# Performance work log

Hardware: AMD Instinct MI355X
Metric: run time of the kernel (lower is better)

## Reference

```python
"""Hybrid chunk-causal streaming-encoder trunk: DEPTH residual layers.

Even layers: one combined input projection feeds two parallel head groups
  A = gated short convolution (LFM2 style, width-3 causal depthwise conv) and
  B = multi-head latent attention (DeepSeek-V3 style, low-rank q / kv, decoupled
      rotary key) with the block-causal chunk mask.
  Each group also gets a SiLU gate path; the gated outputs are concatenated and
  sent through one output projection.
Odd layers: Conformer convolution module (pointwise GLU -> causal depthwise
  conv width 31 -> LayerNorm over channels -> swish -> pointwise), with a SiLU
  gate path.
Every layer: sandwich RMSNorm (pre and post), adaLN shift/scale/gate from the
per-sequence conditioning vector c.

Inputs: x (BATCH, SEQ, D_MODEL) f32, c (BATCH, D_MODEL) f32,
        positions (BATCH, SEQ) int32, plus parameters.
Output: (BATCH, SEQ, D_MODEL).
"""
import jax, jax.numpy as jnp
from jax import lax
import numpy as np

D_MODEL = 1024
BATCH = 4
SEQ = 4096
DEPTH = 4

CHUNK = 64
Q_BLOCK = 128
SC_WIDTH = 512
SC_KERNEL = 3
MLA_HEADS = 8
QK_NOPE = 64
QK_ROPE = 32
V_HEAD = 64
Q_LORA = 256
KV_LORA = 128
MLA_WIDTH = MLA_HEADS * V_HEAD
ROPE_THETA = 10000.0
CONF_WIDTH = D_MODEL
CONF_KERNEL = 31
EVEN_SPLITS = (SC_WIDTH, SC_WIDTH, SC_WIDTH, SC_WIDTH, Q_LORA, KV_LORA, QK_ROPE, MLA_WIDTH)
EVEN_IN = sum(EVEN_SPLITS)
ODD_IN = 3 * CONF_WIDTH
N_EVEN = (DEPTH + 1) // 2
N_ODD = DEPTH // 2
EPS = 1e-6


def rms_norm(x, g):
    xf = x.astype(jnp.float32)
    y = xf * lax.rsqrt(jnp.mean(xf * xf, axis=-1, keepdims=True) + EPS)
    return (y * g.astype(jnp.float32)).astype(x.dtype)


def layer_norm(x, g, b):
    xf = x.astype(jnp.float32)
    mu = jnp.mean(xf, axis=-1, keepdims=True)
    var = jnp.mean(jnp.square(xf - mu), axis=-1, keepdims=True)
    y = (xf - mu) * lax.rsqrt(var + EPS)
    return (y * g.astype(jnp.float32) + b.astype(jnp.float32)).astype(x.dtype)


def split_cols(z, sizes):
    idx = np.cumsum(sizes)[:-1].tolist()
    return jnp.split(z, idx, axis=-1)


def causal_depthwise_conv(u, w, b):
    k, ch = w.shape
    y = lax.conv_general_dilated(u, w[:, None, :].astype(u.dtype), window_strides=(1,),
                                 padding=[(k - 1, 0)], dimension_numbers=('NWC', 'WIO', 'NWC'),
                                 feature_group_count=ch)
    return y + b.astype(u.dtype)


def rope_tables(positions):
    inv_freq = 1.0 / (ROPE_THETA ** (jnp.arange(0, QK_ROPE, 2, dtype=jnp.float32) / QK_ROPE))
    ang = positions.astype(jnp.float32)[..., None] * inv_freq
    return jnp.cos(ang), jnp.sin(ang)


def apply_rope(t, cos, sin):
    tf = t.astype(jnp.float32)
    t1, t2 = jnp.split(tf, 2, axis=-1)
    return jnp.concatenate([t1 * cos - t2 * sin, t2 * cos + t1 * sin], axis=-1).astype(t.dtype)


def block_causal_attention(q, k, v):
    b, h, s, dqk = q.shape
    nb = s // Q_BLOCK
    scale = 1.0 / np.sqrt(dqk)
    k_chunk = jnp.arange(s) // CHUNK
    qb = q.reshape(b, h, nb, Q_BLOCK, dqk).transpose(2, 0, 1, 3, 4)

    def one_block(args):
        q_blk, blk = args
        scores = jnp.einsum('bhqd,bhkd->bhqk', q_blk, k, preferred_element_type=jnp.float32) * scale
        q_chunk = (blk * Q_BLOCK + jnp.arange(Q_BLOCK)) // CHUNK
        allowed = k_chunk[None, :] <= q_chunk[:, None]
        scores = jnp.where(allowed, scores, jnp.finfo(jnp.float32).min)
        p = jax.nn.softmax(scores, axis=-1)
        return jnp.einsum('bhqk,bhkd->bhqd', p.astype(v.dtype), v)

    out = lax.map(one_block, (qb, jnp.arange(nb)))
    return out.transpose(1, 0, 3, 2, 4).reshape(b, s, h * v.shape[-1])


def even_mixer(h, cos, sin, w_in, sc_conv_w, sc_conv_b, q_norm_g, kv_norm_g, w_uq, w_ukv, w_out):
    bsz, s, _ = h.shape
    z = h @ w_in
    a_b, a_c, a_x, a_gate, c_q, c_kv, k_rope_raw, b_gate = split_cols(z, EVEN_SPLITS)
    y_a = a_b * causal_depthwise_conv(a_c * a_x, sc_conv_w, sc_conv_b)
    y_a = y_a * jax.nn.silu(a_gate)
    q = (rms_norm(c_q, q_norm_g) @ w_uq).reshape(bsz, s, MLA_HEADS, QK_NOPE + QK_ROPE)
    q_nope, q_rope = q[..., :QK_NOPE], q[..., QK_NOPE:]
    q_rope = apply_rope(q_rope, cos[:, :, None, :], sin[:, :, None, :])
    kv = (rms_norm(c_kv, kv_norm_g) @ w_ukv).reshape(bsz, s, MLA_HEADS, QK_NOPE + V_HEAD)
    k_nope, v = kv[..., :QK_NOPE], kv[..., QK_NOPE:]
    k_rope = apply_rope(k_rope_raw, cos, sin)
    k_rope = jnp.broadcast_to(k_rope[:, :, None, :], (bsz, s, MLA_HEADS, QK_ROPE))
    q_full = jnp.concatenate([q_nope, q_rope], axis=-1).transpose(0, 2, 1, 3)
    k_full = jnp.concatenate([k_nope, k_rope], axis=-1).transpose(0, 2, 1, 3)
    y_b = block_causal_attention(q_full, k_full, v.transpose(0, 2, 1, 3))
    y_b = y_b * jax.nn.silu(b_gate)
    return jnp.concatenate([y_a, y_b], axis=-1) @ w_out


def odd_mixer(h, w_in, conv_w, conv_b, ln_g, ln_b, w_out):
    z = h @ w_in
    val, glu_gate, silu_gate = jnp.split(z, 3, axis=-1)
    u = val * jax.nn.sigmoid(glu_gate)
    u = causal_depthwise_conv(u, conv_w, conv_b)
    u = jax.nn.silu(layer_norm(u, ln_g, ln_b))
    return (u * jax.nn.silu(silu_gate)) @ w_out


def setup_inputs(seed: int = 0) -> dict:
    key = jax.random.key(seed)
    ks = iter(jax.random.split(key, 32))

    def nrm(shape, scale):
        return jax.random.normal(next(ks), shape, jnp.float32) * scale

    d = D_MODEL
    return {
        'x': nrm((BATCH, SEQ, d), 1.0),
        'c': nrm((BATCH, d), 1.0),
        'positions': (jax.random.randint(next(ks), (BATCH, 1), 0, 4096, dtype=jnp.int32)
                      + jnp.arange(SEQ, dtype=jnp.int32)[None, :]),
        'ada_w': nrm((DEPTH, d, 3 * d), 0.5 * d ** -0.5),
        'ada_b': nrm((DEPTH, 3 * d), 0.1),
        'pre_norm_g': 1.0 + nrm((DEPTH, d), 0.05),
        'post_norm_g': 1.0 + nrm((DEPTH, d), 0.05),
        'even_w_in': nrm((N_EVEN, d, EVEN_IN), d ** -0.5),
        'even_sc_conv_w': nrm((N_EVEN, SC_KERNEL, SC_WIDTH), SC_KERNEL ** -0.5),
        'even_sc_conv_b': nrm((N_EVEN, SC_WIDTH), 0.01),
        'even_q_norm_g': 1.0 + nrm((N_EVEN, Q_LORA), 0.05),
        'even_kv_norm_g': 1.0 + nrm((N_EVEN, KV_LORA), 0.05),
        'even_w_uq': nrm((N_EVEN, Q_LORA, MLA_HEADS * (QK_NOPE + QK_ROPE)), Q_LORA ** -0.5),
        'even_w_ukv': nrm((N_EVEN, KV_LORA, MLA_HEADS * (QK_NOPE + V_HEAD)), KV_LORA ** -0.5),
        'even_w_out': nrm((N_EVEN, SC_WIDTH + MLA_WIDTH, d), (SC_WIDTH + MLA_WIDTH) ** -0.5),
        'odd_w_in': nrm((N_ODD, d, ODD_IN), d ** -0.5),
        'odd_conv_w': nrm((N_ODD, CONF_KERNEL, CONF_WIDTH), CONF_KERNEL ** -0.5),
        'odd_conv_b': nrm((N_ODD, CONF_WIDTH), 0.01),
        'odd_ln_g': 1.0 + nrm((N_ODD, CONF_WIDTH), 0.05),
        'odd_ln_b': nrm((N_ODD, CONF_WIDTH), 0.01),
        'odd_w_out': nrm((N_ODD, CONF_WIDTH, d), CONF_WIDTH ** -0.5),
    }


def reference(x, c, positions, ada_w, ada_b, pre_norm_g, post_norm_g,
              even_w_in, even_sc_conv_w, even_sc_conv_b, even_q_norm_g, even_kv_norm_g,
              even_w_uq, even_w_ukv, even_w_out,
              odd_w_in, odd_conv_w, odd_conv_b, odd_ln_g, odd_ln_b, odd_w_out):
    cos, sin = rope_tables(positions)
    c_act = jax.nn.silu(c)
    for layer in range(DEPTH):
        mod = c_act @ ada_w[layer] + ada_b[layer]
        shift, scale, gate = jnp.split(mod, 3, axis=-1)
        h = rms_norm(x, pre_norm_g[layer]) * (1.0 + scale[:, None, :]) + shift[:, None, :]
        i = layer // 2
        if layer % 2 == 0:
            y = even_mixer(h, cos, sin, even_w_in[i], even_sc_conv_w[i], even_sc_conv_b[i],
                           even_q_norm_g[i], even_kv_norm_g[i], even_w_uq[i], even_w_ukv[i],
                           even_w_out[i])
        else:
            y = odd_mixer(h, odd_w_in[i], odd_conv_w[i], odd_conv_b[i], odd_ln_g[i],
                          odd_ln_b[i], odd_w_out[i])
        x = x + gate[:, None, :] * rms_norm(y, post_norm_g[layer])
    return x
```

## Files before the change

### kernel.hip

```cpp
#include <hip/hip_runtime.h>
#include <hip/hip_cooperative_groups.h>
#include <cstdio>
#include <cstdint>
namespace cg = cooperative_groups;

#ifndef MK_ONE_LAUNCH
#define MK_ONE_LAUNCH 1
#endif
#ifndef REP_P0
#define REP_P0 1
#endif
#ifndef REP_NORM0
#define REP_NORM0 1
#endif
#ifndef REP_GIN
#define REP_GIN 1
#endif
#ifndef REP_E2
#define REP_E2 1
#endif
#ifndef REP_ATT
#define REP_ATT 1
#endif
#ifndef REP_GOUT
// ... 396 lines not shown
    for (int r = 0; r < 16; ++r) p1[r] = fmaf(p1[r], C, mnC);
#pragma unroll
    for (int r = 0; r < 16; ++r) p0[r] = __builtin_amdgcn_exp2f(p0[r]);
}
__device__ __forceinline__ void finishSM(f32x16& p0, f32x16& p1, float alpha, float& l_reg, bf16x8& pa0, bf16x8& pa1, bf16x8& pa2, bf16x8& pa3) {
#pragma unroll
    for (int r = 0; r < 16; ++r) p1[r] = __builtin_amdgcn_exp2f(p1[r]);
    float ps = 0;
#pragma unroll
    for (int r = 0; r < 16; ++r) ps += p0[r];
#pragma unroll
    for (int r = 0; r < 16; ++r) ps += p1[r];
    { auto rr = __builtin_amdgcn_permlane32_swap(__float_as_uint(ps), __float_as_uint(ps), false, false);
      ps = __uint_as_float(rr[0]) + __uint_as_float(rr[1]); }
    l_reg = l_reg * alpha + ps;
#define PK4(P, BASE, OUT) do { unsigned a0 = cvtpk(P[BASE + 0], P[BASE + 1]), a1 = cvtpk(P[BASE + 2], P[BASE + 3]);   \
    unsigned b0 = cvtpk(P[BASE + 4], P[BASE + 5]), b1 = cvtpk(P[BASE + 6], P[BASE + 7]);                              \
    auto r0 = __builtin_amdgcn_permlane32_swap(a0, b0, false, false); auto r1 = __builtin_amdgcn_permlane32_swap(a1, b1, false, false); \
    u32x4 w = {r0[0], r1[0], r0[1], r1[1]}; OUT = *reinterpret_cast<bf16x8*>(&w); } while (0)
    PK4(p0, 0, pa0); PK4(p0, 8, pa1); PK4(p1, 0, pa2); PK4(p1, 8, pa3);
#undef PK4
}
__device__ __forceinline__ void qkt(f32x16& p0, f32x16& p1, const char* Ks, const bf16x8* qr, int r32, int hi, bool active) {
    if (active) {
        p0 = f32x16{}; p1 = f32x16{};
#pragma unroll
        for (int d0 = 0; d0 < 6; ++d0) { const int cb = (d0 * 16 + hi * 8) * 2;
            const bf16x8 b0 = *reinterpret_cast<const bf16x8*>(Ks + KSWZ(r32, cb));
            const bf16x8 b1 = *reinterpret_cast<const bf16x8*>(Ks + KSWZ(32 + r32, cb));
            p0 = __builtin_amdgcn_mfma_f32_32x32x16_bf16(b0, qr[d0], p0, 0, 0, 0);
            p1 = __builtin_amdgcn_mfma_f32_32x32x16_bf16(b1, qr[d0], p1, 0, 0, 0); }
    } else {
#pragma unroll
        for (int r = 0; r < 16; ++r) { p0[r] = -1e30f; p1[r] = -1e30f; }
    }
}
__device__ __forceinline__ int v_st(int k, int c) { const int kk = (k & ~0xC) | ((k & 4) << 1) | ((k & 8) >> 1); return ((kk >> 3) * 2 + (c >> 5)) * 512 + ((kk & 7) * 32 + (c & 31)) * 2; }
__device__ __forceinline__ int v_rd_base(int lane) { return ((lane & 3) << 3) | (((lane >> 2) & 3) << 6) | (((lane >> 4) & 1) << 5) | (((lane >> 5) & 1) << 8); }
constexpr int v_rd_off(int d0, int ks, int half) { return d0 * 512 + ks * 2048 + half * 1024; }
template <int OFF> __device__ __forceinline__ s16x4 tr_read(int vb) {
    s16x4 r; asm volatile("ds_read_b64_tr_b16 %0, %1 offset:%2" : "=&v"(r) : "v"(vb), "i"(OFF) : "memory"); return r;
}
template <int D0> __device__ __forceinline__ void pv_one(f32x16& od, int vb, bf16x8 pa0, bf16x8 pa1, bf16x8 pa2, bf16x8 pa3) {
    const s16x4 l0 = tr_read<v_rd_off(D0, 0, 0)>(vb), h0 = tr_read<v_rd_off(D0, 0, 1)>(vb), l1 = tr_read<v_rd_off(D0, 1, 0)>(vb), h1 = tr_read<v_rd_off(D0, 1, 1)>(vb);
    const s16x4 l2 = tr_read<v_rd_off(D0, 2, 0)>(vb), h2 = tr_read<v_rd_off(D0, 2, 1)>(vb), l3 = tr_read<v_rd_off(D0, 3, 0)>(vb), h3 = tr_read<v_rd_off(D0, 3, 1)>(vb);
    asm volatile("s_waitcnt lgkmcnt(0)" ::: "memory"); SBAR();
#define PK(L, H) (bf16x8){L[0], L[1], L[2], L[3], H[0], H[1], H[2], H[3]}
    od = __builtin_amdgcn_mfma_f32_32x32x16_bf16(pa0, PK(l0, h0), od, 0, 0, 0);
    od = __builtin_amdgcn_mfma_f32_32x32x16_bf16(pa1, PK(l1, h1), od, 0, 0, 0);
    od = __builtin_amdgcn_mfma_f32_32x32x16_bf16(pa2, PK(l2, h2), od, 0, 0, 0);
    od = __builtin_amdgcn_mfma_f32_32x32x16_bf16(pa3, PK(l3, h3), od, 0, 0, 0);
#undef PK
}
__device__ __forceinline__ void pv_d0(f32x16* o, int vb, bf16x8 pa0, bf16x8 pa1, bf16x8 pa2, bf16x8 pa3) {
    pv_one<0>(o[0], vb, pa0, pa1, pa2, pa3); pv_one<1>(o[1], vb, pa0, pa1, pa2, pa3);
}

__device__ __forceinline__ void attn_unit(int b, int h, int qb, const bf16* __restrict__ Q, const bf16* __restrict__ KV, const bf16* __restrict__ KR,
                                          const bf16* __restrict__ Z, bf16* __restrict__ CAT, const float* __restrict__ cosT, const float* __restrict__ sinT, char* lds, int wave_s) {
    const int tid = opaque_tid(wave_s), wid = tid >> 6, lane = tid & 63, r32 = lane & 31, hi = lane >> 5;
    char* V_lds = lds; char* K_lds = lds + 2 * SHM_V;
    float* ws = (float*)(lds + 2 * SHM_V + 2 * SHM_K) + wid * 64; float* li_l = ws; float* al_l = ws + 32;
    float m_reg = -1e30f, l_reg = 0; f32x16 o[2] = {}; bf16x8 qr[6];
    const long rowbase = (long)b * SEQ; const int q0 = qb * 256;
    const bf16* Qw = Q + (rowbase + q0 + wid * 32 + r32) * 768 + h * 96 + hi * 8;
#pragma unroll
    for (int d0 = 0; d0 < 6; ++d0) qr[d0] = *reinterpret_cast<const bf16x8*>(Qw + d0 * 16);
    {
        const size_t qrow = (size_t)(rowbase + q0 + wid * 32 + r32);
        const f32x4 c0 = *(const f32x4*)(cosT + qrow * 16 + 8 * hi), c1 = *(const f32x4*)(cosT + qrow * 16 + 8 * hi + 4);
        const f32x4 s0 = *(const f32x4*)(sinT + qrow * 16 + 8 * hi), s1 = *(const f32x4*)(sinT + qrow * 16 + 8 * hi + 4);
        const u32x4 t1w = __builtin_bit_cast(u32x4, qr[4]), t2w = __builtin_bit_cast(u32x4, qr[5]); u32x4 o1, o2;
#pragma unroll
        for (int q = 0; q < 4; ++q) { const float cl = q < 2 ? c0[2 * q] : c1[2 * q - 4], ch = q < 2 ? c0[2 * q + 1] : c1[2 * q - 3];
            const float sl = q < 2 ? s0[2 * q] : s1[2 * q - 4], sh = q < 2 ? s0[2 * q + 1] : s1[2 * q - 3];
            const float a_lo = bflo(t1w[q]), a_hi = bfhi(t1w[q]), b_lo = bflo(t2w[q]), b_hi = bfhi(t2w[q]);
            o1[q] = cvtpk(a_lo * cl - b_lo * sl, a_hi * ch - b_hi * sh); o2[q] = cvtpk(b_lo * cl + a_lo * sl, b_hi * ch + a_hi * sh); }
        qr[4] = __builtin_bit_cast(bf16x8, o1); qr[5] = __builtin_bit_cast(bf16x8, o2);
    }
    const int sr = tid >> 3, sc = (tid & 7) * 8, sr2 = (tid & 255) >> 2, sc2 = (tid & 3) * 8;
    const int vst = v_st(sr, sc), kst = KSWZ(sr, sc * 2), kst2 = KSWZ(sr2, (64 + sc2) * 2);
    const bf16* kvsrc = KV + (rowbase + sr) * 1024 + h * 128 + sc;
    const bf16* krsrc = KR + (rowbase + sr2) * 32 + sc2;
    const int vb0 = (int)(uintptr_t)V_lds + v_rd_base(lane);
    struct { bf16x8 kn, vv, kr; } sr_[2];
#define SLOAD(i, k0) do { sr_[i].kn = *reinterpret_cast<const bf16x8*>(kvsrc + (long)(k0) * 1024); sr_[i].vv = *reinterpret_cast<const bf16x8*>(kvsrc + (long)(k0) * 1024 + 64); \
    sr_[i].kr = *reinterpret_cast<const bf16x8*>(krsrc + (long)(k0) * 32); } while (0)
#define SWRITE(bb, i) do { *(bf16x8*)(V_lds + (bb) * SHM_V + vst) = sr_[i].vv; *(bf16x8*)(K_lds + (bb) * SHM_K + kst) = sr_[i].kn; *(bf16x8*)(K_lds + (bb) * SHM_K + kst2) = sr_[i].kr; } while (0)
#define SWAIT() asm volatile("s_waitcnt vmcnt(3)" ::: "memory")
#define RESC(a) do { if (__any((a) < 1.f)) { if (hi == 0) al_l[r32] = (a); asm volatile("s_waitcnt lgkmcnt(0)" ::: "memory"); \
    _Pragma("unroll") for (int d = 0; d < 2; ++d) _Pragma("unroll") for (int r = 0; r < 16; ++r) o[d][r] *= al_l[crow(r, hi)]; } } while (0)
    f32x16 pA0, pA1, pB0, pB1; float mnA, mnB, alA, alB; bf16x8 pa0, pa1, pa2, pa3;
    const int NT = q0 / 64 + 4, jmax = q0 / 64 + (wid >> 1);
    SLOAD(0, 0); asm volatile("s_waitcnt vmcnt(0)" ::: "memory"); SWRITE(0, 0); __syncthreads();
    qkt(pA0, pA1, K_lds, qr, r32, hi, true); partialSM(pA0, pA1, m_reg, mnA, alA);
    SLOAD(1, 64); if (2 < NT) SLOAD(0, 128);
    SWAIT(); SWRITE(1, 1); __syncthreads();
    for (int j = 1; j + 1 < NT; j += 2) {
        SBAR(); qkt(pB0, pB1, K_lds + SHM_K, qr, r32, hi, j <= jmax);
        finishSM(pA0, pA1, alA, l_reg, pa0, pa1, pa2, pa3); SBAR();
        SLOAD(1, (j + 2) * 64); SBAR();
        pv_d0(o, vb0, pa0, pa1, pa2, pa3); partialSM(pB0, pB1, m_reg, mnB, alB);
        __syncthreads(); SWAIT(); SWRITE(0, 0);
        RESC(alB); __syncthreads();
        SBAR(); qkt(pA0, pA1, K_lds, qr, r32, hi, j + 1 <= jmax);
        finishSM(pB0, pB1, alB, l_reg, pa0, pa1, pa2, pa3); SBAR();
        if (j + 3 < NT) SLOAD(0, (j + 3) * 64); SBAR();
        pv_d0(o, vb0 + SHM_V, pa0, pa1, pa2, pa3); partialSM(pA0, pA1, m_reg, mnA, alA);
        __syncthreads(); SWAIT(); SWRITE(1, 1);
        RESC(alA); __syncthreads();
    }
    SBAR(); qkt(pB0, pB1, K_lds + SHM_K, qr, r32, hi, NT - 1 <= jmax);
    finishSM(pA0, pA1, alA, l_reg, pa0, pa1, pa2, pa3); SBAR();
    pv_d0(o, vb0, pa0, pa1, pa2, pa3); partialSM(pB0, pB1, m_reg, mnB, alB);
    __syncthreads(); RESC(alB);
    finishSM(pB0, pB1, alB, l_reg, pa0, pa1, pa2, pa3); SBAR();
    pv_d0(o, vb0 + SHM_V, pa0, pa1, pa2, pa3);
    if (hi == 0) li_l[r32] = l_reg; asm volatile("s_waitcnt lgkmcnt(0)" ::: "memory");
    float rli[16];
#pragma unroll
    for (int r = 0; r < 16; ++r) rli[r] = __builtin_amdgcn_rcpf(li_l[crow(r, hi)]);
    const long orow0 = rowbase + q0 + wid * 32;
#pragma unroll
    for (int r = 0; r < 16; ++r) { const long row = orow0 + crow(r, hi);
#pragma unroll
        for (int d0 = 0; d0 < 2; ++d0) { const float gz = bflo((unsigned)Z[row * ZLD + COL_BG + h * 64 + d0 * 32 + r32]);
            const float v = o[d0][r] * rli[r] * siluf_(gz);
            CAT[row * 1024 + 512 + h * 64 + d0 * 32 + r32] = (bf16)(cvtpk(v, v) & 0xffffu); } }
    __syncthreads();
#undef SLOAD
#undef SWRITE
#undef SWAIT
#undef RESC
}
#undef SBAR
}

struct Args {
    const float* x; const float* c; const int* pos; const float* ada_w; const float* ada_b; const float* pre_g; const float* post_g;
    const float* e_win; const float* e_scw; const float* e_scb; const float* e_qg; const float* e_kvg; const float* e_wuq; const float* e_wukv; const float* e_wout;
    const float* o_win; const float* o_cw; const float* o_cb; const float* o_lng; const float* o_lnb; const float* o_wout;
    float* out; unsigned char* ws; int ph_lo, ph_hi;
};

__device__ __forceinline__ void tr_item(const float* __restrict__ W, int N, const float* __restrict__ gk, bf16* __restrict__ WT, int ldt, int dst_row0, float* scr, int k0, int n0, int lane) {
#pragma unroll 8
    for (int i = 0; i < 32; ++i) { const int kk = 2 * i + (lane >> 5); float v = W[(size_t)(k0 + kk) * N + n0 + (lane & 31)]; if (gk) v *= gk[k0 + kk]; scr[kk * 33 + (lane & 31)] = v; }
    asm volatile("s_waitcnt lgkmcnt(0)" ::: "memory");
    const int c = lane & 7;
#pragma unroll
    for (int j = 0; j < 4; ++j) { const int n = (lane >> 3) + 8 * j; const float* s = scr + (8 * c) * 33 + n;
        u32x4 o; o.x = cvtpk(s[0 * 33], s[1 * 33]); o.y = cvtpk(s[2 * 33], s[3 * 33]); o.z = cvtpk(s[4 * 33], s[5 * 33]); o.w = cvtpk(s[6 * 33], s[7 * 33]);
        *(u32x4*)(WT + (size_t)(dst_row0 + n) * ldt + k0 + 8 * c) = o; }
    asm volatile("s_waitcnt lgkmcnt(0)" ::: "memory");
}

__device__ __forceinline__ void p0_phase(const Args& a, char* lds, int G, int wave_s) {
    const int tid = opaque_tid(wave_s), lane = tid & 63, wave = wave_s;
    unsigned char* ws = a.ws;
    {
        float* cact = (float*)lds; float* part = (float*)(lds + 16384); float* mod = (float*)(ws + WS_MOD);
        for (int task = blockIdx.x; task < 192; task += G) {
            const int l = task / 48, n0 = (task % 48) * 64;
            for (int i = tid; i < 4096; i += 512) { const float v = a.c[i]; cact[i] = siluf_(v); }
            __syncthreads();
            const float* W = a.ada_w + (size_t)l * 1024 * 3072 + n0 + lane; const int k0 = wave * 128;
            float a0 = 0.f, a1 = 0.f, a2 = 0.f, a3 = 0.f;
#pragma unroll 8
            for (int k = 0; k < 128; ++k) { const float w = W[(size_t)(k0 + k) * 3072]; a0 += cact[k0 + k] * w; a1 += cact[1024 + k0 + k] * w; a2 += cact[2048 + k0 + k] * w; a3 += cact[3072 + k0 + k] * w; }
            part[(wave * 4 + 0) * 64 + lane] = a0; part[(wave * 4 + 1) * 64 + lane] = a1; part[(wave * 4 + 2) * 64 + lane] = a2; part[(wave * 4 + 3) * 64 + lane] = a3;
            __syncthreads();
            if (tid < 256) { const int b = tid >> 6, j = tid & 63; float s = 0.f;
#pragma unroll
                for (int w = 0; w < 8; ++w) s += part[(w * 4 + b) * 64 + j];
                mod[(size_t)(l * 4 + b) * 3072 + n0 + j] = s + a.ada_b[l * 3072 + n0 + j]; }
            __syncthreads();
        }
    }
    {
        float* scr = (float*)(lds + wave * 16384);
        const int gw = blockIdx.x * 8 + wave, NGW = G * 8;
        constexpr int I_EW = 16 * 93, I_UQ = 4 * 24, I_UKV = 2 * 32, I_WO = 16 * 32, I_OW = 16 * 96;
        constexpr int NITEMS = 2 * (I_EW + I_UQ + I_UKV + I_WO + I_OW + I_WO);
        for (int it = gw; it < NITEMS; it += NGW) {
            int r = it;
            if (r < 2 * I_EW) { const int li = r / I_EW, rr = r % I_EW, kb = rr / 93, nb = rr % 93;
                tr_item(a.e_win + (size_t)li * 1024 * EVEN_IN, EVEN_IN, nullptr, (bf16*)(ws + WS_EWIN) + (size_t)li * 3072 * 1024, 1024, 32 * nb, scr, 64 * kb, 32 * nb, lane); continue; } r -= 2 * I_EW;
            if (r < 2 * I_OW) { const int li = r / I_OW, rr = r % I_OW, kb = rr / 96, nb = rr % 96; const int n0 = 32 * nb;
                int drow; if (n0 < 2048) { const int part = n0 >> 10, ch = n0 & 1023; drow = 256 * (ch >> 7) + 128 * part + (ch & 127); } else drow = n0;
                tr_item(a.o_win + (size_t)li * 1024 * 3072, 3072, nullptr, (bf16*)(ws + WS_OWIN) + (size_t)li * 3072 * 1024, 1024, drow, scr, 64 * kb, n0, lane); continue; } r -= 2 * I_OW;
            if (r < 2 * I_WO) { const int li = r / I_WO, rr = r % I_WO, kb = rr / 32, nb = rr % 32;
                tr_item(a.e_wout + (size_t)li * 1024 * 1024, 1024, nullptr, (bf16*)(ws + WS_EWOUT) + (size_t)li * 1024 * 1024, 1024, 32 * nb, scr, 64 * kb, 32 * nb, lane); continue; } r -= 2 * I_WO;
            if (r < 2 * I_WO) { const int li = r / I_WO, rr = r % I_WO, kb = rr / 32, nb = rr % 32;
                tr_item(a.o_wout + (size_t)li * 1024 * 1024, 1024, nullptr, (bf16*)(ws + WS_OWOUT) + (size_t)li * 1024 * 1024, 1024, 32 * nb, scr, 64 * kb, 32 * nb, lane); continue; } r -= 2 * I_WO;
            if (r < 2 * I_UQ) { const int li = r / I_UQ, rr = r % I_UQ, kb = rr / 24, nb = rr % 24;
                tr_item(a.e_wuq + (size_t)li * 256 * 768, 768, a.e_qg + li * 256, (bf16*)(ws + WS_WUQ) + (size_t)li * 768 * 256, 256, 32 * nb, scr, 64 * kb, 32 * nb, lane); continue; } r -= 2 * I_UQ;
            { const int li = r / I_UKV, rr = r % I_UKV, kb = rr / 32, nb = rr % 32;
                tr_item(a.e_wukv + (size_t)li * 128 * 1024, 1024, a.e_kvg + li * 128, (bf16*)(ws + WS_WUKV) + (size_t)li * 1024 * 128, 128, 32 * nb, scr, 64 * kb, 32 * nb, lane); }
        }
    }
    {
        const int gt = blockIdx.x * 512 + tid, NGT = G * 512;
        for (int e = gt; e < 2 * 96 * 128; e += NGT) { const int li = e / (96 * 128), rr = e % (96 * 128);
            *(u32x4*)((bf16*)(ws + WS_EWIN) + (size_t)li * 3072 * 1024 + (size_t)EVEN_IN * 1024 + (size_t)rr * 8) = (u32x4){0u, 0u, 0u, 0u}; }
        float* cosT = (float*)(ws + WS_COS); float* sinT = (float*)(ws + WS_SIN);
        for (int e = gt; e < M * 16; e += NGT) { const int m = e >> 4, i = e & 15;
            const float inv_freq = 1.0f / powf(10000.0f, (float)(2 * i) * (1.0f / 32.0f));
            const float x = (float)a.pos[m] * inv_freq;
            const float n = rintf(x * 0.15915494309189535f);
            float r = fmaf(-n, 6.28125f, x); r = fmaf(-n, 1.9353071795864769e-3f, r);
            cosT[e] = cosf(r); sinT[e] = sinf(r); }
    }
}

template <bool HAS_POST, bool HAS_PRE>
__device__ __forceinline__ void norm_phase(const float* __restrict__ xin, float* __restrict__ xout, bf16* Hb, const float* mod_prev, const float* postg, const float* mod_next, const float* preg,
                                           int G, int wave_s) {
    const int tid = opaque_tid(wave_s), lane = tid & 63, wave = wave_s;
    const int gw = blockIdx.x * 8 + wave, NGW = G * 8;
    for (int ch = gw; ch < M / 8; ch += NGW) {
        const int row0 = ch * 8, b = row0 / SEQ;
        f32x4 GA[4], PB[4], SH[4];
#pragma unroll
        for (int j = 0; j < 4; ++j) { const int c = 4 * lane + 256 * j;
            if (HAS_POST) { GA[j] = *(const f32x4*)(mod_prev + (size_t)b * 3072 + 2048 + c) * *(const f32x4*)(postg + c); }
            if (HAS_PRE) { PB[j] = *(const f32x4*)(preg + c) * (*(const f32x4*)(mod_next + (size_t)b * 3072 + 1024 + c) + 1.0f); SH[j] = *(const f32x4*)(mod_next + (size_t)b * 3072 + c); } }
#pragma unroll 2
        for (int rr = 0; rr < 8; ++rr) { const size_t row = row0 + rr;
            f32x4 xv[4];
#pragma unroll
            for (int j = 0; j < 4; ++j) xv[j] = *(const f32x4*)(xin + row * DM + 4 * lane + 256 * j);
            if (HAS_POST) {
                f32x4 yv[4]; float s = 0.f;
#pragma unroll
                for (int j = 0; j < 4; ++j) { const u32x2 w = *(const u32x2*)(Hb + row * DM + 4 * lane + 256 * j); yv[j] = (f32x4){bflo(w.x), bfhi(w.x), bflo(w.y), bfhi(w.y)};
                    s += (yv[j][0] * yv[j][0] + yv[j][1] * yv[j][1]) + (yv[j][2] * yv[j][2] + yv[j][3] * yv[j][3]); }
                const float rstd = rsqrtf(wave_sum(s) * (1.f / DM) + EPS);
#pragma unroll
                for (int j = 0; j < 4; ++j) { xv[j] = xv[j] + GA[j] * (yv[j] * rstd); *(f32x4*)(xout + row * DM + 4 * lane + 256 * j) = xv[j]; }
            }
            if (HAS_PRE) {
                float s = 0.f;
#pragma unroll
                for (int j = 0; j < 4; ++j) s += (xv[j][0] * xv[j][0] + xv[j][1] * xv[j][1]) + (xv[j][2] * xv[j][2] + xv[j][3] * xv[j][3]);
                const float rstd = rsqrtf(wave_sum(s) * (1.f / DM) + EPS);
#pragma unroll
                for (int j = 0; j < 4; ++j) { const f32x4 hv = (xv[j] * rstd) * PB[j] + SH[j]; u32x2 w; w.x = cvtpk(hv[0], hv[1]); w.y = cvtpk(hv[2], hv[3]);
                    *(u32x2*)(Hb + row * DM + 4 * lane + 256 * j) = w; }
            }
        }
    }
}

__device__ __forceinline__ void ew_even_phase(const bf16* __restrict__ Z, bf16* __restrict__ CAT, bf16* __restrict__ KR, const float* __restrict__ scw, const float* __restrict__ scb,
                                              const float* __restrict__ cosT, const float* __restrict__ sinT, int G, int wave_s) {
    const int tid = opaque_tid(wave_s), lane = tid & 63, wave = wave_s;
    const int gw = blockIdx.x * 8 + wave, NGW = G * 8;
    const int c0 = 8 * lane;
    float w0[8], w1[8], w2[8], bb[8];
#pragma unroll
    for (int j = 0; j < 8; ++j) { w0[j] = scw[c0 + j]; w1[j] = scw[512 + c0 + j]; w2[j] = scw[1024 + c0 + j]; bb[j] = scb[c0 + j]; }
    for (int ch = gw; ch < M / 8; ch += NGW) {
        const int row0 = ch * 8, s0 = row0 % SEQ;
        float pm2[8], pm1[8];
        if (s0 == 0) {
#pragma unroll
            for (int j = 0; j < 8; ++j) { pm2[j] = 0.f; pm1[j] = 0.f; }
        } else {
            const u32x4 c2 = *(const u32x4*)(Z + (size_t)(row0 - 2) * ZLD + 512 + c0), x2 = *(const u32x4*)(Z + (size_t)(row0 - 2) * ZLD + 1024 + c0);
            const u32x4 c1 = *(const u32x4*)(Z + (size_t)(row0 - 1) * ZLD + 512 + c0), x1 = *(const u32x4*)(Z + (size_t)(row0 - 1) * ZLD + 1024 + c0);
#pragma unroll
            for (int q = 0; q < 4; ++q) { pm2[2 * q] = bflo(c2[q]) * bflo(x2[q]); pm2[2 * q + 1] = bfhi(c2[q]) * bfhi(x2[q]); pm1[2 * q] = bflo(c1[q]) * bflo(x1[q]); pm1[2 * q + 1] = bfhi(c1[q]) * bfhi(x1[q]); }
        }
#pragma unroll 2
        for (int rr = 0; rr < 8; ++rr) { const size_t row = row0 + rr; const bf16* zr = Z + row * ZLD;
            const u32x4 vb = *(const u32x4*)(zr + c0), vc = *(const u32x4*)(zr + 512 + c0), vx = *(const u32x4*)(zr + 1024 + c0), vg = *(const u32x4*)(zr + 1536 + c0);
            float p[8], ab[8], ag[8];
#pragma unroll
            for (int q = 0; q < 4; ++q) { p[2 * q] = bflo(vc[q]) * bflo(vx[q]); p[2 * q + 1] = bfhi(vc[q]) * bfhi(vx[q]); ab[2 * q] = bflo(vb[q]); ab[2 * q + 1] = bfhi(vb[q]); ag[2 * q] = bflo(vg[q]); ag[2 * q + 1] = bfhi(vg[q]); }
            float o[8];
#pragma unroll
            for (int j = 0; j < 8; ++j) { const float cv = w0[j] * pm2[j] + w1[j] * pm1[j] + w2[j] * p[j] + bb[j]; o[j] = ab[j] * cv * siluf_(ag[j]); pm2[j] = pm1[j]; pm1[j] = p[j]; }
            u32x4 w; w.x = cvtpk(o[0], o[1]); w.y = cvtpk(o[2], o[3]); w.z = cvtpk(o[4], o[5]); w.w = cvtpk(o[6], o[7]);
            *(u32x4*)(CAT + row * 1024 + c0) = w;
            if (lane < 16) { const float t1 = bflo((unsigned)zr[COL_KR + lane]), t2 = bflo((unsigned)zr[COL_KR + 16 + lane]); const float cs = cosT[row * 16 + lane], sn = sinT[row * 16 + lane];
                const float o1 = t1 * cs - t2 * sn, o2 = t2 * cs + t1 * sn;
                KR[row * 32 + lane] = (bf16)(cvtpk(o1, o1) & 0xffffu); KR[row * 32 + 16 + lane] = (bf16)(cvtpk(o2, o2) & 0xffffu); }
        }
    }
}

__device__ __forceinline__ void conv_odd_phase(const bf16* __restrict__ U, const bf16* __restrict__ SG, bf16* __restrict__ A2, const float* __restrict__ cw, const float* __restrict__ cb,
                                               const float* __restrict__ lng, const float* __restrict__ lnb, char* lds, int G, int wave_s) {
    const int tid = opaque_tid(wave_s), lane = tid & 63, wave = wave_s;
    typedef float f32x2 __attribute__((ext_vector_type(2)));
    float* cbuf = (float*)lds;
    f32x2 w[31];
#pragma unroll
    for (int k = 0; k < 31; ++k) w[k] = *(const f32x2*)(cw + k * 1024 + 2 * tid);
    const f32x2 bias = *(const f32x2*)(cb + 2 * tid);
    f32x4 lg[4], lb[4];
#pragma unroll
    for (int j = 0; j < 4; ++j) { lg[j] = *(const f32x4*)(lng + 4 * lane + 256 * j); lb[j] = *(const f32x4*)(lnb + 4 * lane + 256 * j); }
    for (int tile = blockIdx.x; tile < M / 16; tile += G) {
        const int t0 = tile * 16, s0 = t0 % SEQ;
        f32x2 acc[16];
#pragma unroll
        for (int j = 0; j < 16; ++j) acc[j] = bias;
#pragma unroll
        for (int i = 0; i < 46; ++i) {
            f32x2 v = (f32x2){0.f, 0.f};
            if (s0 - 30 + i >= 0) { const unsigned uw = *(const unsigned*)(U + (size_t)(t0 - 30 + i) * 1024 + 2 * tid); v = (f32x2){bflo(uw), bfhi(uw)}; }
#pragma unroll
            for (int j = 0; j < 16; ++j) { const int k = i - j; if (k >= 0 && k <= 30) acc[j] += w[k] * v; }
        }
#pragma unroll
        for (int j = 0; j < 16; ++j) *(f32x2*)(cbuf + j * 1024 + 2 * tid) = acc[j];
        __syncthreads();
#pragma unroll
        for (int jj = 0; jj < 2; ++jj) { const int j = 2 * wave + jj; const size_t row = t0 + j;
            f32x4 v[4]; float s = 0.f;
#pragma unroll
            for (int q = 0; q < 4; ++q) { v[q] = *(const f32x4*)(cbuf + j * 1024 + 4 * lane + 256 * q); s += (v[q][0] + v[q][1]) + (v[q][2] + v[q][3]); }
            const float mean = wave_sum(s) * (1.f / 1024.f); float s2 = 0.f;
#pragma unroll
            for (int q = 0; q < 4; ++q) { v[q] = v[q] - mean; s2 += (v[q][0] * v[q][0] + v[q][1] * v[q][1]) + (v[q][2] * v[q][2] + v[q][3] * v[q][3]); }
            const float rstd = rsqrtf(wave_sum(s2) * (1.f / 1024.f) + EPS);
#pragma unroll
            for (int q = 0; q < 4; ++q) { const u32x2 gw_ = *(const u32x2*)(SG + row * 1024 + 4 * lane + 256 * q);
                f32x4 y = (v[q] * rstd) * lg[q] + lb[q];
                const f32x4 sg = (f32x4){bflo(gw_.x), bfhi(gw_.x), bflo(gw_.y), bfhi(gw_.y)};
#pragma unroll
                for (int e = 0; e < 4; ++e) y[e] = siluf_(y[e]) * sg[e];
                u32x2 ow; ow.x = cvtpk(y[0], y[1]); ow.y = cvtpk(y[2], y[3]);
                *(u32x2*)(A2 + row * 1024 + 4 * lane + 256 * q) = ow; }
        }
        __syncthreads();
    }
}

__global__ void __launch_bounds__(512, 2) mk_fwd(Args a) {
    extern __shared__ __attribute__((aligned(16))) unsigned char lds[];
    cg::grid_group grid = cg::this_grid();
    const int G = gridDim.x;
    const int wave_s = __builtin_amdgcn_readfirstlane((int)threadIdx.x >> 6);
    const int vcu = (G % 8 == 0) ? ((int)blockIdx.x % 8) * (G / 8) + (int)blockIdx.x / 8 : (int)blockIdx.x;
    unsigned char* ws = a.ws;
    float* mod = (float*)(ws + WS_MOD); float* ssq_q = (float*)(ws + WS_SSQ_Q); float* ssq_kv = (float*)(ws + WS_SSQ_KV);
    float* cosT = (float*)(ws + WS_COS); float* sinT = (float*)(ws + WS_SIN);
    bf16* KR = (bf16*)(ws + WS_KR); bf16* Hb = (bf16*)(ws + WS_H); bf16* Zb = (bf16*)(ws + WS_Z); bf16* KVb = (bf16*)(ws + WS_KV); bf16* CAT = (bf16*)(ws + WS_CAT);
    PG8_LAS unsigned char* ldsL = (PG8_LAS unsigned char*)lds;
    volatile LAS unsigned* bst = (volatile LAS unsigned*)(ldsL + 131072 + 64);
    if (threadIdx.x < 2) bst[threadIdx.x] = 0u;
    __syncthreads();
    XcdBarrier xbar = xcd_barrier_post((unsigned*)ws, bst);
    int ph = 0; const int lo = a.ph_lo, hi = a.ph_hi;
#define PH_BEGIN(REP) if (ph >= lo && ph < hi) { _Pragma("unroll") for (int rep_ = 0; rep_ < (REP); ++rep_) {
#define PH_END } } ++ph; if (ph > lo && ph < hi) { _Pragma("unroll") for (int rs_ = 0; rs_ < REP_SYNC; ++rs_) { if (ph == 1) grid.sync(); else xcd_barrier(xbar); } }

    PH_BEGIN(REP_P0) p0_phase(a, (char*)lds, G, wave_s); PH_END
    PH_BEGIN(REP_NORM0) norm_phase<false, true>(a.x, nullptr, Hb, nullptr, nullptr, mod, a.pre_g, G, wave_s); PH_END

#define LAYER_BODY(layer) do { \
        const int li = layer >> 1; \
        if ((layer & 1) == 0) { \
            PH_BEGIN(REP_GIN) \
                pg8::Gemm g{Hb, 1024, (const bf16*)(ws + WS_EWIN) + (size_t)li * 3072 * 1024, 1024, M, 3072, 1024, wave_s}; pg8::StaticOrder S; S.init(M, 3072, G, (int)blockIdx.x); \
                EpiEvenIn E{Zb, ssq_q, ssq_kv}; \
                pg8::gemm_phase<EpiEvenIn, pg8::StaticOrder, true, true>(ldsL, g, S, E); \
            PH_END \
            PH_BEGIN(REP_E2) \
                { pg8::Gemm g{Zb + COL_CQ, ZLD, (const bf16*)(ws + WS_WUQ) + (size_t)li * 768 * 256, 256, M, 768, 256, wave_s}; pg8::StaticOrder S; S.init(M, 768, G, (int)blockIdx.x); \
                  EpiQ E{Hb, ssq_q}; \
                  pg8::gemm_phase<EpiQ, pg8::StaticOrder, true, true>(ldsL, g, S, E); } \
                { pg8::Gemm g{Zb + COL_CKV, ZLD, (const bf16*)(ws + WS_WUKV) + (size_t)li * 1024 * 128, 128, M, 1024, 128, wave_s}; pg8::StaticOrder S; S.init(M, 1024, G, (int)blockIdx.x); \
                  EpiKV E{KVb, ssq_kv}; \
                  pg8::gemm_phase<EpiKV, pg8::StaticOrder, true, true>(ldsL, g, S, E); } \
                ew_even_phase(Zb, CAT, KR, a.e_scw + li * 3 * 512, a.e_scb + li * 512, cosT, sinT, G, wave_s); \
            PH_END \
            PH_BEGIN(REP_ATT) \
                for (int pi = vcu; pi < 256; pi += G) { const int bh = pi >> 3, s = pi & 7; \
                    att::attn_unit(bh >> 3, bh & 7, 15 - s, Hb, KVb, KR, Zb, CAT, cosT, sinT, (char*)lds, wave_s); \
                    att::attn_unit(bh >> 3, bh & 7, s, Hb, KVb, KR, Zb, CAT, cosT, sinT, (char*)lds, wave_s); } \
            PH_END \
            PH_BEGIN(REP_GOUT) \
                pg8::Gemm g{CAT, 1024, (const bf16*)(ws + WS_EWOUT) + (size_t)li * 1024 * 1024, 1024, M, 1024, 1024, wave_s}; pg8::StaticOrder S; S.init(M, 1024, G, (int)blockIdx.x); \
                EpiPlain E{Hb, 1024}; \
                pg8::gemm_phase<EpiPlain, pg8::StaticOrder, true, true>(ldsL, g, S, E); \
            PH_END \
        } else { \
            PH_BEGIN(REP_GIN) \
                pg8::Gemm g{Hb, 1024, (const bf16*)(ws + WS_OWIN) + (size_t)li * 3072 * 1024, 1024, M, 3072, 1024, wave_s}; pg8::StaticOrder S; S.init(M, 3072, G, (int)blockIdx.x); \
                EpiOddIn E{Zb, Zb + (size_t)M * 1024}; \
                pg8::gemm_phase<EpiOddIn, pg8::StaticOrder, true, true>(ldsL, g, S, E); \
            PH_END \
            PH_BEGIN(REP_CONV) \
                conv_odd_phase(Zb, Zb + (size_t)M * 1024, CAT, a.o_cw + li * 31 * 1024, a.o_cb + li * 1024, a.o_lng + li * 1024, a.o_lnb + li * 1024, (char*)lds, G, wave_s); \
            PH_END \
            PH_BEGIN(REP_GOUT) \
                pg8::Gemm g{CAT, 1024, (const bf16*)(ws + WS_OWOUT) + (size_t)li * 1024 * 1024, 1024, M, 1024, 1024, wave_s}; pg8::StaticOrder S; S.init(M, 1024, G, (int)blockIdx.x); \
                EpiPlain E{Hb, 1024}; \
                pg8::gemm_phase<EpiPlain, pg8::StaticOrder, true, true>(ldsL, g, S, E); \
            PH_END \
        } \
        PH_BEGIN(1) \
            const float* xin = (layer == 0) ? a.x : a.out; \
            if (layer < 3) norm_phase<true, true>(xin, a.out, Hb, mod + (size_t)layer * 4 * 3072, a.post_g + layer * 1024, mod + (size_t)(layer + 1) * 4 * 3072, a.pre_g + (layer + 1) * 1024, G, wave_s); \
            else norm_phase<true, false>(xin, a.out, Hb, mod + (size_t)layer * 4 * 3072, a.post_g + layer * 1024, nullptr, nullptr, G, wave_s); \
        PH_END \
    } while (0)
    LAYER_BODY(0); LAYER_BODY(1); LAYER_BODY(2); LAYER_BODY(3);
#undef LAYER_BODY
#undef PH_BEGIN
#undef PH_END
}

constexpr int N_PHASES = 2 + 5 + 4 + 5 + 4;

extern "C" void kernel_launch(void* const* d_in, const int* in_sizes, int n_in, void* d_out, int out_size, void* d_ws, size_t ws_size, hipStream_t stream) {
    static int grid = 0;
    if (grid == 0) {
        if (n_in != 21 || in_sizes[0] != M * DM || out_size != M * DM || ws_size < WS_END) { fprintf(stderr, "kernel_launch: unexpected shapes (n_in %d, ws %zu)\n", n_in, ws_size); grid = -1; return; }
        int dev = 0, cus = 0, per_cu = 0;
        hipGetDevice(&dev); hipDeviceGetAttribute(&cus, hipDeviceAttributeMultiprocessorCount, dev);
        if (hipFuncSetAttribute((const void*)mk_fwd, hipFuncAttributeMaxDynamicSharedMemorySize, LDS_BYTES) != hipSuccess) { fprintf(stderr, "kernel_launch: hipFuncSetAttribute failed\n"); grid = -1; return; }
        if (hipOccupancyMaxActiveBlocksPerMultiprocessor(&per_cu, (const void*)mk_fwd, 512, LDS_BYTES) != hipSuccess || per_cu < 1) { fprintf(stderr, "kernel_launch: occupancy query says %d\n", per_cu); per_cu = 1; }
        (void)hipGetLastError();
        grid = cus;
        fprintf(stderr, "kernel_launch: cus %d per_cu %d grid %d\n", cus, per_cu, grid);
    }
    if (grid < 0) return;
    Args a{};
    a.x = (const float*)d_in[0]; a.c = (const float*)d_in[1]; a.pos = (const int*)d_in[2]; a.ada_w = (const float*)d_in[3]; a.ada_b = (const float*)d_in[4];
    a.pre_g = (const float*)d_in[5]; a.post_g = (const float*)d_in[6]; a.e_win = (const float*)d_in[7]; a.e_scw = (const float*)d_in[8]; a.e_scb = (const float*)d_in[9];
    a.e_qg = (const float*)d_in[10]; a.e_kvg = (const float*)d_in[11]; a.e_wuq = (const float*)d_in[12]; a.e_wukv = (const float*)d_in[13]; a.e_wout = (const float*)d_in[14];
    a.o_win = (const float*)d_in[15]; a.o_cw = (const float*)d_in[16]; a.o_cb = (const float*)d_in[17]; a.o_lng = (const float*)d_in[18]; a.o_lnb = (const float*)d_in[19]; a.o_wout = (const float*)d_in[20];
    a.out = (float*)d_out; a.ws = (unsigned char*)d_ws;
#if MK_ONE_LAUNCH
    if (hipMemsetAsync(d_ws, 0, 16384, stream) != hipSuccess) { fprintf(stderr, "kernel_launch: memset failed\n"); return; }
    a.ph_lo = 0; a.ph_hi = N_PHASES;
    void* args[] = {&a};
    hipError_t e = hipLaunchCooperativeKernel((const void*)mk_fwd, dim3(grid), dim3(512), args, LDS_BYTES, stream);
    if (e != hipSuccess) fprintf(stderr, "kernel_launch: cooperative launch failed: %s (grid %d)\n", hipGetErrorString(e), grid);
#else
    for (int p = 0; p < N_PHASES; ++p) { a.ph_lo = p; a.ph_hi = p + 1; hipLaunchKernelGGL(mk_fwd, dim3(grid), dim3(512), LDS_BYTES, stream, a); }
#endif
}
```

Baseline: 1.362 ms.

## Process conformer depthwise conv in 64-row runs with register-resident sliding window

The odd-layer causal depthwise conv now handles 64-row runs per block instead of independent 16-row tiles. Input rows are kept in a register sliding window, so the 30-row halo is loaded once per run rather than once per 16-row tile. The next 16 rows are prefetched while the current sub-tile computes. The LDS staging buffer is double-buffered so only one barrier is needed per sub-tile. This cuts redundant global loads of U, in exchange for more registers (46+16 words) and fewer, coarser work items per block, which may reduce load balance.

```diff
diff --git a/kernel.hip b/kernel.hip
--- a/kernel.hip
+++ b/kernel.hip
@@ -722,38 +722,59 @@
     f32x4 lg[4], lb[4];
 #pragma unroll
     for (int j = 0; j < 4; ++j) { lg[j] = *(const f32x4*)(lng + 4 * lane + 256 * j); lb[j] = *(const f32x4*)(lnb + 4 * lane + 256 * j); }
-    for (int tile = blockIdx.x; tile < M / 16; tile += G) {
-        const int t0 = tile * 16, s0 = t0 % SEQ;
-        f32x2 acc[16];
-#pragma unroll
-        for (int j = 0; j < 16; ++j) acc[j] = bias;
-#pragma unroll
-        for (int i = 0; i < 46; ++i) {
-            f32x2 v = (f32x2){0.f, 0.f};
-            if (s0 - 30 + i >= 0) { const unsigned uw = *(const unsigned*)(U + (size_t)(t0 - 30 + i) * 1024 + 2 * tid); v = (f32x2){bflo(uw), bfhi(uw)}; }
-#pragma unroll
-            for (int j = 0; j < 16; ++j) { const int k = i - j; if (k >= 0 && k <= 30) acc[j] += w[k] * v; }
-        }
-#pragma unroll
-        for (int j = 0; j < 16; ++j) *(f32x2*)(cbuf + j * 1024 + 2 * tid) = acc[j];
-        __syncthreads();
-#pragma unroll
-        for (int jj = 0; jj < 2; ++jj) { const int j = 2 * wave + jj; const size_t row = t0 + j;
-            f32x4 v[4]; float s = 0.f;
-#pragma unroll
-            for (int q = 0; q < 4; ++q) { v[q] = *(const f32x4*)(cbuf + j * 1024 + 4 * lane + 256 * q); s += (v[q][0] + v[q][1]) + (v[q][2] + v[q][3]); }
-            const float mean = wave_sum(s) * (1.f / 1024.f); float s2 = 0.f;
-#pragma unroll
-            for (int q = 0; q < 4; ++q) { v[q] = v[q] - mean; s2 += (v[q][0] * v[q][0] + v[q][1] * v[q][1]) + (v[q][2] * v[q][2] + v[q][3] * v[q][3]); }
-            const float rstd = rsqrtf(wave_sum(s2) * (1.f / 1024.f) + EPS);
-#pragma unroll
-            for (int q = 0; q < 4; ++q) { const u32x2 gw_ = *(const u32x2*)(SG + row * 1024 + 4 * lane + 256 * q);
-                f32x4 y = (v[q] * rstd) * lg[q] + lb[q];
-                const f32x4 sg = (f32x4){bflo(gw_.x), bfhi(gw_.x), bflo(gw_.y), bfhi(gw_.y)};
-#pragma unroll
-                for (int e = 0; e < 4; ++e) y[e] = siluf_(y[e]) * sg[e];
-                u32x2 ow; ow.x = cvtpk(y[0], y[1]); ow.y = cvtpk(y[2], y[3]);
-                *(u32x2*)(A2 + row * 1024 + 4 * lane + 256 * q) = ow; }
+    for (int run = blockIdx.x; run < M / 64; run += G) {
+        const int tr = run * 64; const bool halo = (tr % SEQ) != 0;
+        const bf16* Ub = U + (size_t)tr * 1024 + 2 * tid;
+        unsigned uv[46];
+#pragma unroll
+        for (int i = 0; i < 30; ++i) uv[i] = halo ? *(const unsigned*)(Ub + (long)(i - 30) * 1024) : 0u;
+#pragma unroll
+        for (int i = 0; i < 16; ++i) uv[30 + i] = *(const unsigned*)(Ub + (long)i * 1024);
+#pragma unroll 1
+        for (int c = 0; c < 4; ++c) {
+            const int t0 = tr + 16 * c; float* cb_ = cbuf + (c & 1) * 16384;
+            unsigned nu[16];
+            if (c < 3) {
+#pragma unroll
+                for (int i = 0; i < 16; ++i) nu[i] = *(const unsigned*)(Ub + (long)(16 * (c + 1) + i) * 1024);
+            } else {
+#pragma unroll
+                for (int i = 0; i < 16; ++i) nu[i] = 0u;
+            }
+            f32x2 acc[16];
+#pragma unroll
+            for (int j = 0; j < 16; ++j) acc[j] = bias;
+#pragma unroll
+            for (int i = 0; i < 46; ++i) {
+                const f32x2 v = (f32x2){bflo(uv[i]), bfhi(uv[i])};
+#pragma unroll
+                for (int j = 0; j < 16; ++j) { const int k = i - j; if (k >= 0 && k <= 30) acc[j] += w[k] * v; }
+            }
+#pragma unroll
+            for (int j = 0; j < 16; ++j) *(f32x2*)(cb_ + j * 1024 + 2 * tid) = acc[j];
+            __syncthreads();
+#pragma unroll
+            for (int jj = 0; jj < 2; ++jj) { const int j = 2 * wave + jj; const size_t row = t0 + j;
+                f32x4 v[4]; float s = 0.f;
+#pragma unroll
+                for (int q = 0; q < 4; ++q) { v[q] = *(const f32x4*)(cb_ + j * 1024 + 4 * lane + 256 * q); s += (v[q][0] + v[q][1]) + (v[q][2] + v[q][3]); }
+                const float mean = wave_sum(s) * (1.f / 1024.f); float s2 = 0.f;
+#pragma unroll
+                for (int q = 0; q < 4; ++q) { v[q] = v[q] - mean; s2 += (v[q][0] * v[q][0] + v[q][1] * v[q][1]) + (v[q][2] * v[q][2] + v[q][3] * v[q][3]); }
+                const float rstd = rsqrtf(wave_sum(s2) * (1.f / 1024.f) + EPS);
+#pragma unroll
+                for (int q = 0; q < 4; ++q) { const u32x2 gw_ = *(const u32x2*)(SG + row * 1024 + 4 * lane + 256 * q);
+                    f32x4 y = (v[q] * rstd) * lg[q] + lb[q];
+                    const f32x4 sg = (f32x4){bflo(gw_.x), bfhi(gw_.x), bflo(gw_.y), bfhi(gw_.y)};
+#pragma unroll
+                    for (int e = 0; e < 4; ++e) y[e] = siluf_(y[e]) * sg[e];
+                    u32x2 ow; ow.x = cvtpk(y[0], y[1]); ow.y = cvtpk(y[2], y[3]);
+                    *(u32x2*)(A2 + row * 1024 + 4 * lane + 256 * q) = ow; }
+            }
+#pragma unroll
+            for (int i = 0; i < 30; ++i) uv[i] = uv[i + 16];
+#pragma unroll
+            for (int i = 0; i < 16; ++i) uv[30 + i] = nu[i];
         }
         __syncthreads();
     }
```

New measurement: 1.280 ms. 6.0% less time.
